# Kernel optimization log

Hardware: AMD Instinct MI355X
Metric: run time of the kernel (lower is better)

## Reference

```python
"""Hybrid bidirectional encoder layer stack (parallel gated branches), applied to two request groups with shared weights.

Each layer: adaLN-modulated RMSNorm -> ONE combined input projection whose columns are partitioned into
  branch A (windowed GQA, +-128 tokens, per-head sink logit, ALiBi): q, k, v, SiLU gate path
  branch B (multi-head latent attention, DeepSeek-V3 style, decoupled rotary key): q latent, kv latent, rotary key, SiLU gate path
  merge gates: one per-channel sigmoid gate (D_MODEL wide) per branch.
Each branch output * silu(gate path) is projected to D_MODEL, the two are merged by the sigmoid gates,
then one output projection; residual add scaled by the adaLN gate. One final RMSNorm.

Inputs:  x_prompt (BATCH, SEQ, D_MODEL), x_sample (DEC_BATCH, DEC_SEQ, D_MODEL),
         c_prompt (BATCH, D_MODEL), c_sample (DEC_BATCH, D_MODEL), weights stacked over DEPTH.
Outputs: (y_prompt (BATCH, SEQ, D_MODEL), y_sample (DEC_BATCH, DEC_SEQ, D_MODEL)).
"""
import jax
import jax.numpy as jnp
from jax import lax

D_MODEL = 1024
BATCH = 4
SEQ = 4096
DEPTH = 1
DEC_BATCH = 2
DEC_SEQ = 16384

HEAD_DIM = 64
A_HEADS = D_MODEL // 128
A_KV_HEADS = 2
A_GROUP = A_HEADS // A_KV_HEADS
A_WIDTH = A_HEADS * HEAD_DIM
A_KV_WIDTH = A_KV_HEADS * HEAD_DIM
WINDOW = 128
BLOCK = 128
B_HEADS = D_MODEL // 128
Q_LORA = 3 * D_MODEL // 8
KV_LORA = D_MODEL // 4
NOPE_DIM = 64
ROPE_DIM = 32
V_DIM = 64
B_WIDTH = B_HEADS * V_DIM
ROPE_THETA = 10000.0
EPS = 1e-6

IN_WIDTHS = (A_WIDTH, A_KV_WIDTH, A_KV_WIDTH, A_WIDTH, Q_LORA, KV_LORA, ROPE_DIM, B_WIDTH, 2 * D_MODEL)
IN_SPLITS = tuple(sum(IN_WIDTHS[: i + 1]) for i in range(len(IN_WIDTHS) - 1))
D_IN = sum(IN_WIDTHS)


def rms_norm(x, gain):
    x32 = x.astype(jnp.float32)
    y = x32 * lax.rsqrt(jnp.mean(x32 * x32, axis=-1, keepdims=True) + EPS)
    return (y * gain.astype(jnp.float32)).astype(x.dtype)


def alibi_slopes(n):
    start = 2.0 ** (-8.0 / n)
    return start ** jnp.arange(1, n + 1, dtype=jnp.float32)


def rope_tables(S, dtype):
    inv = 1.0 / (ROPE_THETA ** (jnp.arange(0, ROPE_DIM, 2, dtype=jnp.float32) / ROPE_DIM))
    ang = jnp.arange(S, dtype=jnp.float32)[:, None] * inv[None, :]
    return jnp.cos(ang).astype(dtype), jnp.sin(ang).astype(dtype)


def apply_rope(x, cos, sin):
    x1, x2 = jnp.split(x, 2, axis=-1)
    return jnp.concatenate([x1 * cos - x2 * sin, x1 * sin + x2 * cos], axis=-1)


def windowed_gqa(q, k, v, sink):
    """Bidirectional banded GQA: |t - s| <= WINDOW, ALiBi penalty, per-head sink logit.
    q (B,S,A_WIDTH), k/v (B,S,A_KV_WIDTH), sink (A_HEADS,) -> (B,S,A_WIDTH)."""
    B, S, _ = q.shape
    nb = S // BLOCK
    q = q.reshape(B, nb, BLOCK, A_KV_HEADS, A_GROUP, HEAD_DIM) * (HEAD_DIM ** -0.5)
    pad = ((0, 0), (BLOCK, BLOCK), (0, 0), (0, 0))
    kp = jnp.pad(k.reshape(B, S, A_KV_HEADS, HEAD_DIM), pad).reshape(B, nb + 2, BLOCK, A_KV_HEADS, HEAD_DIM)
    vp = jnp.pad(v.reshape(B, S, A_KV_HEADS, HEAD_DIM), pad).reshape(B, nb + 2, BLOCK, A_KV_HEADS, HEAD_DIM)
    kb = jnp.concatenate([kp[:, :-2], kp[:, 1:-1], kp[:, 2:]], axis=2)
    vb = jnp.concatenate([vp[:, :-2], vp[:, 1:-1], vp[:, 2:]], axis=2)
    s = jnp.einsum("bnqhgd,bnkhd->bnhgqk", q, kb).astype(jnp.float32)
    qi = jnp.arange(BLOCK)
    kj = jnp.arange(3 * BLOCK)
    rel = kj[None, :] - BLOCK - qi[:, None]
    kpos = jnp.arange(nb)[:, None] * BLOCK - BLOCK + kj[None, :]
    valid = (jnp.abs(rel) <= WINDOW)[None] & ((kpos >= 0) & (kpos < S))[:, None, :]
    dist = jnp.abs(rel).astype(jnp.float32)
    bias = (-alibi_slopes(A_HEADS)[:, None, None] * dist[None]).reshape(A_KV_HEADS, A_GROUP, BLOCK, 3 * BLOCK)
    s = jnp.where(valid[None, :, None, None], s + bias[None, None], -1e30)
    sink_l = sink.astype(jnp.float32).reshape(A_KV_HEADS, A_GROUP)[None, None, :, :, None, None]
    m = jnp.maximum(jnp.max(s, axis=-1, keepdims=True), sink_l)
    p = jnp.exp(s - m)
    denom = jnp.sum(p, axis=-1, keepdims=True) + jnp.exp(sink_l - m)
    p = (p / denom).astype(vb.dtype)
    o = jnp.einsum("bnhgqk,bnkhd->bnqhgd", p, vb)
    return o.reshape(B, S, A_WIDTH)


def mla(cq, ckv, kr, g_q, w_uq, g_kv, w_ukv):
    """Multi-head latent attention, bidirectional, swept over 128-query blocks.
    cq (B,S,Q_LORA), ckv (B,S,KV_LORA), kr (B,S,ROPE_DIM) -> (B,S,B_WIDTH)."""
    B, S, _ = cq.shape
    nb = S // BLOCK
    q = (rms_norm(cq, g_q) @ w_uq).reshape(B, S, B_HEADS, NOPE_DIM + ROPE_DIM)
    q_nope, q_rope = q[..., :NOPE_DIM], q[..., NOPE_DIM:]
    kv = (rms_norm(ckv, g_kv) @ w_ukv).reshape(B, S, B_HEADS, NOPE_DIM + V_DIM)
    k_nope, v = kv[..., :NOPE_DIM], kv[..., NOPE_DIM:]
    cos, sin = rope_tables(S, cq.dtype)
    q_rope = apply_rope(q_rope, cos[:, None, :], sin[:, None, :])
    k_rope = apply_rope(kr, cos, sin)
    scale = (NOPE_DIM + ROPE_DIM) ** -0.5
    q = jnp.concatenate([q_nope, q_rope], axis=-1) * scale
    k = jnp.concatenate([k_nope, jnp.broadcast_to(k_rope[:, :, None, :], (B, S, B_HEADS, ROPE_DIM))], axis=-1)
    qb = q.reshape(B, nb, BLOCK, B_HEADS, NOPE_DIM + ROPE_DIM).transpose(1, 0, 2, 3, 4)

    def attend(q_blk):
        s = jnp.einsum("bqhd,bkhd->bhqk", q_blk, k).astype(jnp.float32)
        p = jax.nn.softmax(s, axis=-1).astype(v.dtype)
        return jnp.einsum("bhqk,bkhd->bqhd", p, v)

    o = lax.map(attend, qb)
    return o.transpose(1, 0, 2, 3, 4).reshape(B, S, B_WIDTH)


def encoder_layer(x, c, w_ada, b_ada, g_norm, w_in, g_q, w_uq, g_kv, w_ukv, sink, w_oa, w_ob, w_out):
    mod = jax.nn.silu(c) @ w_ada + b_ada
    shift, scale, gate_res = jnp.split(mod, 3, axis=-1)
    h = rms_norm(x, g_norm) * (1.0 + scale[:, None, :]) + shift[:, None, :]
    proj = h @ w_in
    qa, ka, va, za, cq, ckv, kr, zb, gm = jnp.split(proj, IN_SPLITS, axis=-1)
    ya = windowed_gqa(qa, ka, va, sink) * jax.nn.silu(za)
    yb = mla(cq, ckv, kr, g_q, w_uq, g_kv, w_ukv) * jax.nn.silu(zb)
    ga, gb = jnp.split(jax.nn.sigmoid(gm), 2, axis=-1)
    merged = ga * (ya @ w_oa) + gb * (yb @ w_ob)
    return x + gate_res[:, None, :] * (merged @ w_out)


def setup_inputs(seed: int = 0) -> dict:
    key = jax.random.key(seed)
    ks = jax.random.split(key, 20)
    f32 = jnp.float32
    nrm = lambda k, shape, s: jax.random.normal(k, shape, f32) * s
    return {
        "x_prompt": nrm(ks[0], (BATCH, SEQ, D_MODEL), 1.0),
        "x_sample": nrm(ks[1], (DEC_BATCH, DEC_SEQ, D_MODEL), 1.0),
        "c_prompt": nrm(ks[2], (BATCH, D_MODEL), 1.0),
        "c_sample": nrm(ks[3], (DEC_BATCH, D_MODEL), 1.0),
        "w_ada": nrm(ks[4], (DEPTH, D_MODEL, 3 * D_MODEL), 0.5 * D_MODEL ** -0.5),
        "b_ada": nrm(ks[5], (DEPTH, 3 * D_MODEL), 0.01),
        "g_norm": 1.0 + nrm(ks[6], (DEPTH, D_MODEL), 0.01),
        "w_in": nrm(ks[7], (DEPTH, D_MODEL, D_IN), D_MODEL ** -0.5),
        "g_q": 1.0 + nrm(ks[8], (DEPTH, Q_LORA), 0.01),
        "w_uq": nrm(ks[9], (DEPTH, Q_LORA, B_HEADS * (NOPE_DIM + ROPE_DIM)), Q_LORA ** -0.5),
        "g_kv": 1.0 + nrm(ks[10], (DEPTH, KV_LORA), 0.01),
        "w_ukv": nrm(ks[11], (DEPTH, KV_LORA, B_HEADS * (NOPE_DIM + V_DIM)), KV_LORA ** -0.5),
        "sink": nrm(ks[12], (DEPTH, A_HEADS), 0.5),
        "w_oa": nrm(ks[13], (DEPTH, A_WIDTH, D_MODEL), A_WIDTH ** -0.5),
        "w_ob": nrm(ks[14], (DEPTH, B_WIDTH, D_MODEL), B_WIDTH ** -0.5),
        "w_out": nrm(ks[15], (DEPTH, D_MODEL, D_MODEL), D_MODEL ** -0.5),
        "g_final": 1.0 + nrm(ks[16], (D_MODEL,), 0.01),
    }


def reference(x_prompt, x_sample, c_prompt, c_sample, w_ada, b_ada, g_norm, w_in, g_q, w_uq, g_kv, w_ukv,
              sink, w_oa, w_ob, w_out, g_final):
    def trunk(x, c):
        for l in range(DEPTH):
            x = encoder_layer(x, c, w_ada[l], b_ada[l], g_norm[l], w_in[l], g_q[l], w_uq[l], g_kv[l], w_ukv[l],
                              sink[l], w_oa[l], w_ob[l], w_out[l])
        return rms_norm(x, g_final)

    y_prompt = trunk(x_prompt, c_prompt)
    y_sample = trunk(x_sample, c_sample)
    return (y_prompt, y_sample)
```

## Files before the change

### kernel.hip

```cpp
#include <hip/hip_runtime.h>
#include <hip/hip_cooperative_groups.h>
#include <cstdio>
#include <cstdint>
namespace cg = cooperative_groups;

#ifndef MK_N_LAUNCHES
#define MK_N_LAUNCHES 1
#endif

constexpr int DM = 1024;
constexpr int NB_P = 4, S_P = 4096, NB_S = 2, S_S = 16384;
constexpr int M_P = NB_P * S_P, M_S = NB_S * S_S, M = M_P + M_S;
constexpr int D_IN = 4512, N_IN = 4608;
constexpr int NBATCH = NB_P + NB_S;
constexpr float EPS = 1e-6f;
constexpr float LOG2E = 1.4426950408889634f;
constexpr float QA_SCALE = 0.125f * LOG2E;
constexpr float QB_SCALE = 0.10206207261596575f * LOG2E;

constexpr size_t MiB = 1u << 20;
constexpr size_t WS_MOD = 0;
constexpr size_t MOD_BYTES = (size_t)NBATCH * 3 * DM * 4;
constexpr size_t WS_KMAX = WS_MOD + MOD_BYTES;
constexpr size_t ZERO_BYTES = MOD_BYTES + 256;
constexpr size_t WS_ROPE = 128 * 1024;
constexpr size_t WS_WIN = WS_ROPE + 2 * MiB;
constexpr size_t WS_WUQ = WS_WIN + (size_t)N_IN * DM * 2;
constexpr size_t WS_WUKV = WS_WUQ + (size_t)768 * 384 * 2;
constexpr size_t WS_WOA = WS_WUKV + (size_t)1024 * 256 * 2;
constexpr size_t WS_WOB = WS_WOA + (size_t)1024 * 512 * 2;
constexpr size_t WS_WOUT = WS_WOB + (size_t)1024 * 512 * 2;
constexpr size_t WS_RSQ = WS_WOUT + (size_t)1024 * 1024 * 2;
constexpr size_t WS_RSKV = WS_RSQ + (size_t)M * 4;
static_assert(WS_RSKV + (size_t)M * 4 <= 20 * MiB, "small region");
constexpr size_t WS_R1 = 20 * MiB;
constexpr size_t WS_R2 = WS_R1 + 96 * MiB;
constexpr size_t WS_R3 = WS_R2 + 72 * MiB;
constexpr size_t WS_R4 = WS_R3 + 96 * MiB;
constexpr size_t WS_KN = WS_R4 + 72 * MiB;
constexpr size_t WS_VB = WS_KN + 48 * MiB;
constexpr size_t WS_KR = WS_VB + 48 * MiB;
constexpr size_t WS_END = WS_KR + 3 * MiB;

typedef unsigned short bf16_t;
typedef short bf16x8 __attribute__((ext_vector_type(8)));
typedef short s16x4 __attribute__((ext_vector_type(4)));
typedef float f32x4 __attribute__((ext_vector_type(4)));
typedef float f32x2 __attribute__((ext_vector_type(2)));
typedef float f32x16 __attribute__((ext_vector_type(16)));
typedef unsigned u32x4 __attribute__((ext_vector_type(4)));
typedef unsigned u32x2 __attribute__((ext_vector_type(2)));
#define LAS __attribute__((address_space(3)))

__device__ __forceinline__ unsigned cvt_pk_bf16(float lo, float hi) { unsigned r; asm volatile("v_cvt_pk_bf16_f32 %0, %1, %2" : "=v"(r) : "v"(lo), "v"(hi)); return r; }
__device__ __forceinline__ float bf_lo(unsigned w) { return __uint_as_float(w << 16); }
__device__ __forceinline__ float bf_hi(unsigned w) { return __uint_as_float(w & 0xffff0000u); }
__device__ __forceinline__ float sigmoidf_fast(float v) { return __builtin_amdgcn_rcpf(1.0f + __builtin_amdgcn_exp2f(-v * LOG2E)); }
__device__ __forceinline__ float wave_sum(float v) {
#pragma unroll
    for (int o = 1; o < 64; o <<= 1) v += __shfl_xor(v, o);
    return v;
}
__device__ __forceinline__ int batch_of_row(int row) { return row < M_P ? (row >> 12) : NB_P + ((row - M_P) >> 14); }
__device__ __forceinline__ int pos_of_row(int row) { return row < M_P ? (row & (S_P - 1)) : ((row - M_P) & (S_S - 1)); }

namespace pg8 {
constexpr int BM = 256, BK = 64, HALF = 128, HTB = HALF * BK * 2, STAGE_BYTES = 8 * HTB, NXCD = 8, WGM = 8;
__host__ __device__ __forceinline__ int lds_byte(int r, int c) { const int st = (r >> 4) * 2 + (c >> 5), rr = r & 15, cc = c & 31, ob = rr * 64 + cc * 2; return st * 1024 + (ob ^ (((ob >> 9) & 1) << 5)); }
__host__ __device__ __forceinline__ void stage_rc(int b, int& R, int& C) { const int st = b / 1024, sb = b % 1024, swz = sb ^ (((sb >> 9) & 1) << 5); R = (st >> 1) * 16 + swz / 64; C = (st & 1) * 32 + (swz % 64) / 2; }
__host__ __device__ __forceinline__ int perm32(int rho) { const int n = rho >> 4, i = rho & 15; return 8 * (i >> 2) + 4 * n + (i & 3); }

struct Unit { int pm, pn; };
struct Gemm { const bf16_t* A; const bf16_t* Bt; int M, N, K, lda; };

struct StaticOrder {
    int nM, nN, nwg, G, c;
    __device__ void init(int M_, int N_, int G_, int c_) { nM = M_ / BM; nN = N_ / BM; nwg = nM * nN; G = G_; c = c_; }
    __device__ bool next(int i, Unit& u) const {
        const long L = (long)i * G + c; if (L >= nwg) return false;
        int wgid = (int)L; { const int q = nwg / NXCD, r = nwg % NXCD, xcd = wgid % NXCD, off = wgid / NXCD; wgid = (xcd < r ? xcd * (q + 1) : r * (q + 1) + (xcd - r) * q) + off; }
        const int nig = WGM * nN, gid = wgid / nig, fm = gid * WGM, gsz = (nM - fm) < WGM ? (nM - fm) : WGM;
        u.pm = fm + ((wgid % nig) % gsz); u.pn = (wgid % nig) / gsz; return true;
    }
};

template <class Epi, int K, int LDA, bool ALIGN_EPI = true>
__device__ __forceinline__ void gemm_phase(LAS unsigned char* lds, const Gemm g, const StaticOrder& S, const Epi& E) {
    int tid = threadIdx.x; asm volatile("" : "+v"(tid));
    const int wid = __builtin_amdgcn_readfirstlane(tid >> 6), lane = tid & 63, wr = wid >> 2, wc = wid & 3, fr = lane & 15, fq = lane >> 4;
    constexpr int nt = K / BK, lda = LDA;
    unsigned voffA[2], voffB[2];
#pragma unroll
    for (int i = 0; i < 2; ++i) { int R, C; stage_rc(tid * 16 + i * 8192, R, C); const int Rb = (R & ~31) + perm32(R & 31);
        voffA[i] = (unsigned)(R * lda + C) * 2u; voffB[i] = (unsigned)(Rb * K + C) * 2u; }
    const size_t kstep = (size_t)(BK * 2);
    const size_t hstepA = (size_t)HALF * lda * 2, tstepA = 2 * hstepA;
    const size_t hstepB = (size_t)HALF * K * 2, tstepB = 2 * hstepB;
    const unsigned ldsw = (unsigned)wid * 1024u;
    const int aoff = lds_byte(wr * 64 + fr, fq * 8), boff = lds_byte(wc * 32 + fr, fq * 8);
#define PG8_SA(b, h) (((b) * 2 + (h)) * HTB)
#define PG8_SB(b, h) ((4 + (b) * 2 + (h)) * HTB)
#define PG8_STAGE(bufoff, gbase, voff) do { _Pragma("unroll") for (int _i = 0; _i < 2; ++_i) \
        __builtin_amdgcn_global_load_lds((const unsigned*)((const char*)(gbase) + (voff)[_i]), (LAS unsigned*)(lds + (bufoff) + ldsw + _i * 8192), 16, 0, 0); } while (0)
#define PG8_LDA(dst, b, h) do { _Pragma("unroll") for (int m = 0; m < 4; ++m) _Pragma("unroll") for (int k = 0; k < 2; ++k) dst[m][k] = *(const LAS bf16x8*)(lds + PG8_SA(b, h) + aoff + m * 2048 + k * 1024); } while (0)
#define PG8_LDB(dst, b, h) do { _Pragma("unroll") for (int n = 0; n < 2; ++n) _Pragma("unroll") for (int k = 0; k < 2; ++k) dst[n][k] = *(const LAS bf16x8*)(lds + PG8_SB(b, h) + boff + n * 2048 + k * 1024); } while (0)
#define PG8_MMA(ai, bj, At, Bt) do { __builtin_amdgcn_s_setprio(1); _Pragma("unroll") for (int m = 0; m < 4; ++m) _Pragma("unroll") for (int n = 0; n < 2; ++n) _Pragma("unroll") for (int k = 0; k < 2; ++k) \
        acc[ai][bj][m][n] = __builtin_amdgcn_mfma_f32_16x16x32_bf16(Bt[n][k], At[m][k], acc[ai][bj][m][n], 0, 0, 0); __builtin_amdgcn_s_setprio(0); } while (0)
// ... 406 lines not shown
    KRD(2);  SBAR(); GAPA3(C0 = MFMA(kf[0],  qr[0], negm), P0[2],  P0[3],  P0[4],  pw0[0] = PKW(P0, 0),  pw0); \
    KRD(3);  SBAR(); GAPA3(C1 = MFMA(kf[1],  qr[0], negm), P0[5],  P0[6],  P0[7],  pw0[1] = PKW(P0, 2),  pw0); \
    KRD(4);  SBAR(); GAPA3(C0 = MFMA(kf[2],  qr[1], C0),   P0[8],  P0[9],  P0[10], pw0[2] = PKW(P0, 4),  pw0); \
    KRD(5);  SBAR(); GAPA3(C1 = MFMA(kf[3],  qr[1], C1),   P0[11], P0[12], P0[13], pw0[3] = PKW(P0, 6),  pw0); \
    KRD(6);  SBAR(); GAPA3(C0 = MFMA(kf[4],  qr[2], C0),   P0[14], P0[15], P1[0],  pw1[0] = PKW(P0, 8),  pw1); \
    KRD(7);  SBAR(); GAPA3(C1 = MFMA(kf[5],  qr[2], C1),   P1[1],  P1[2],  P1[3],  pw1[1] = PKW(P0, 10), pw1); \
    KRD(8);  SBAR(); GAPA3(C0 = MFMA(kf[6],  qr[3], C0),   P1[4],  P1[5],  P1[6],  pw1[2] = PKW(P0, 12), pw1); \
    KRD(9);  SBAR(); GAPA3(C1 = MFMA(kf[7],  qr[3], C1),   P1[7],  P1[8],  P1[9],  pw1[3] = PKW(P0, 14), pw1); \
    KRD(10); SBAR(); GAPA2(C0 = MFMA(kf[8],  qr[4], C0),   P1[10], P1[11], pw2[0] = PKW(P1, 0),  pw2[1] = PKW(P1, 2),  pw2); \
    KRD(11); SBAR(); GAPA2(C1 = MFMA(kf[9],  qr[4], C1),   P1[12], P1[13], pw2[2] = PKW(P1, 4),  pw2[3] = PKW(P1, 6),  pw2); \
    VRD(0);  SBAR(); GAPA2(C0 = MFMA(kf[10], qr[5], C0),   P1[14], P1[15], pw3[0] = PKW(P1, 8),  pw3[1] = PKW(P1, 10), pw3); \
    VRD(4);  SBAR(); GAPA2(C1 = MFMA(kf[11], qr[5], C1),   0.f,    0.f,    pw3[2] = PKW(P1, 12), pw3[3] = PKW(P1, 14), pw3); \
    l_reg += sacc; \
    if (GK) DMA_K((t) + 3, KS((t) + 3)); if (GV) DMA_V((t) + 1, vs_next); \
    SBAR(); \
    VRD(1); SBAR(); GAPB(o[0] = MFMA(PAF(0), VFR(0), o[0]), C0, 0); \
    VRD(5); SBAR(); GAPB(o[1] = MFMA(PAF(0), VFR(4), o[1]), C0, 4); \
    VRD(2); SBAR(); GAPB(o[0] = MFMA(PAF(1), VFR(1), o[0]), C0, 8); \
    VRD(6); SBAR(); GAPB(o[1] = MFMA(PAF(1), VFR(5), o[1]), C0, 12); \
    VRD(3); SBAR(); GAPB(o[0] = MFMA(PAF(2), VFR(2), o[0]), C1, 0); \
    VRD(7); SBAR(); GAPB(o[1] = MFMA(PAF(2), VFR(6), o[1]), C1, 4); \
    if (GL) { kf[0] = kld(kp0 + KS((t) + 1)); kf[1] = kld(kp0 + KS((t) + 1) + 512); } SBAR(); \
                    GAPB(o[0] = MFMA(PAF(3), VFR(3), o[0]), C1, 8); \
                    GAPB(o[1] = MFMA(PAF(3), VFR(7), o[1]), C1, 12); \
    } while (0)
    int t = 1;
    for (; t + 4 < NT; t += 2) {
        STEP(pB0, pB1, pA0, pA1, t, true, true, true);     WAITB(2, 3); ROT();
        STEP(pA0, pA1, pB0, pB1, t + 1, true, true, true); WAITB(2, 3); ROT();
    }
    STEP(pB0, pB1, pA0, pA1, t, false, true, true);      WAIT_BAR(1); ROT();
    STEP(pA0, pA1, pB0, pB1, t + 1, false, true, true);  WAIT_BAR(0); ROT();
    STEP(pB0, pB1, pA0, pA1, t + 2, false, false, false);
    { float sacc = pB0[0] + pB0[1];
#pragma unroll
      for (int r = 2; r < 16; ++r) sacc += pB0[r];
#pragma unroll
      for (int r = 0; r < 16; ++r) sacc += pB1[r];
      l_reg += sacc;
      pw0 = (u32x4){PKW(pB0, 0), PKW(pB0, 2), PKW(pB0, 4), PKW(pB0, 6)}; pw1 = (u32x4){PKW(pB0, 8), PKW(pB0, 10), PKW(pB0, 12), PKW(pB0, 14)};
      pw2 = (u32x4){PKW(pB1, 0), PKW(pB1, 2), PKW(pB1, 4), PKW(pB1, 6)}; pw3 = (u32x4){PKW(pB1, 8), PKW(pB1, 10), PKW(pB1, 12), PKW(pB1, 14)};
      const lds_cptr vp_ = vp0 + vs_cur; VRD(0); VRD(4); VRD(1); VRD(5); VRD(2); VRD(6); VRD(3); VRD(7);
      o[0] = MFMA(PAF(0), VFR(0), o[0]); o[1] = MFMA(PAF(0), VFR(4), o[1]); o[0] = MFMA(PAF(1), VFR(1), o[0]); o[1] = MFMA(PAF(1), VFR(5), o[1]);
      o[0] = MFMA(PAF(2), VFR(2), o[0]); o[1] = MFMA(PAF(2), VFR(6), o[1]); o[0] = MFMA(PAF(3), VFR(3), o[0]); o[1] = MFMA(PAF(3), VFR(7), o[1]); }
    { auto rr = __builtin_amdgcn_permlane32_swap(__float_as_uint(l_reg), __float_as_uint(l_reg), false, false); l_reg = __uint_as_float(rr[0]) + __uint_as_float(rr[1]); }
    if (hi == 0) wsf[32 + r32] = l_reg; asm volatile("s_waitcnt lgkmcnt(0)" ::: "memory");
    bf16_t* stg = (bf16_t*)(lds + LDS_OST) + wid * 2048;
    const bf16_t* Zw = Zu + (size_t)(wid * 32) * 1024; bf16_t* Ow = Ou + (size_t)(wid * 32) * 512;
#pragma unroll
    for (int r = 0; r < 16; ++r) { const int orow = crow(r, hi); const float rl = __builtin_amdgcn_rcpf(wsf[32 + orow]);
#pragma unroll
        for (int d0 = 0; d0 < 2; ++d0) { const float z = __uint_as_float((unsigned)Zw[(size_t)orow * 1024 + d0 * 32 + r32] << 16);
            stg[orow * 64 + d0 * 32 + r32] = (bf16_t)(cvtpk(o[d0][r] * rl * z, 0.f) & 0xffffu); } }
    asm volatile("s_waitcnt lgkmcnt(0)" ::: "memory");
#pragma unroll
    for (int i = 0; i < 4; ++i) { const int row = i * 8 + (lane >> 3), ch = lane & 7; *(u32x4*)(Ow + (size_t)row * 512 + ch * 8) = *(const u32x4*)(stg + row * 64 + ch * 8); }
    asm volatile("s_waitcnt lgkmcnt(0)\n\ts_barrier" ::: "memory");
#undef DMA_K
#undef DMA_V
#undef WAITB
#undef ROT
#undef KS
#undef EX
#undef PKW
#undef PAF
#undef VFR
#undef VRD
#undef KRD
#undef GAPA3
#undef GAPA2
#undef GAPB
#undef STEP
}
#undef SBAR
#undef PIN
#undef MFMA
#undef WAIT_BAR
}

constexpr int NWAVES = 8;
constexpr int LDS_BYTES = 147456;
static_assert(pg8::STAGE_BYTES <= 131072 && att::LDS_BYTES <= 131072 && mla::LDS_BYTES <= 131072, "LDS map");

struct Params { const float* in[17]; float* out; unsigned char* ws; int ph_lo, ph_hi; };

__device__ const double ROPE_INV[16] = {1.0, 0.5623413251903491, 0.31622776601683794, 0.1778279410038923, 0.1, 0.05623413251903491, 0.03162277660168379, 0.01778279410038923,
                                        0.01, 0.005623413251903491, 0.0031622776601683794, 0.0017782794100389228, 0.001, 0.0005623413251903491, 0.00031622776601683794, 0.00017782794100389227};

__device__ __forceinline__ unsigned f2bf(float f) { unsigned u = __builtin_bit_cast(unsigned, f); return (u + 0x7fffu + ((u >> 16) & 1u)) >> 16; }
__device__ __forceinline__ unsigned pk2(float lo, float hi) { return f2bf(lo) | (f2bf(hi) << 16); }

__device__ __forceinline__ int wsrc_col(int kind, int n, float& cs) {
    cs = 1.f;
    if (kind == 0) {
        if (n < 1280) { if (n < 512) cs = QA_SCALE; return n; }
        if (n < 1792) return n - 1280 + 1952;
        if (n < 2432) return n - 1792 + 1280;
        if (n < 2464) { const int j = n - 2432; return 1920 + (j >> 1) + 16 * (j & 1); }
        if (n < 2560) return -1;
        return n - 2560 + 2464;
    } else if (kind == 1) {
        cs = QB_SCALE; const int h = n / 96, d = n % 96;
        if (d < 64) return h * 96 + d;
        const int j = d - 64; return h * 96 + 64 + (j >> 1) + 16 * (j & 1);
    } else if (kind == 2) {
        if (n < 512) return (n >> 6) * 128 + (n & 63);
        const int q = n - 512; return (q >> 6) * 128 + 64 + (q & 63);
    }
    return n;
}
__device__ __forceinline__ void transpose_item(const float* W, int K, int Nsrc, int Ndst, int kind, const float* kgain, bf16_t* WT, LAS float* scr, int item, int lane) {
    const int nblk = Ndst / 32, kb = item / nblk, nb = item % nblk, k0 = 64 * kb, n0 = 32 * nb;
    float cs; const int src = wsrc_col(kind, n0 + (lane & 31), cs);
#pragma unroll 8
    for (int i = 0; i < 32; ++i) { const int kk = 2 * i + (lane >> 5); float v = 0.f;
        if (src >= 0) { v = W[(size_t)(k0 + kk) * Nsrc + src] * cs; if (kgain) v *= kgain[k0 + kk]; }
        scr[kk * 33 + (lane & 31)] = v; }
    asm volatile("s_waitcnt lgkmcnt(0)" ::: "memory");
    const int c = lane & 7;
#pragma unroll
    for (int j = 0; j < 4; ++j) { const int n = (lane >> 3) + 8 * j; const LAS float* s = scr + (8 * c) * 33 + n;
        u32x4 o; o.x = pk2(s[0 * 33], s[1 * 33]); o.y = pk2(s[2 * 33], s[3 * 33]); o.z = pk2(s[4 * 33], s[5 * 33]); o.w = pk2(s[6 * 33], s[7 * 33]);
        *(u32x4*)(WT + (size_t)(n0 + n) * K + k0 + 8 * c) = o; }
    asm volatile("s_waitcnt lgkmcnt(0)" ::: "memory");
}

__global__ void __launch_bounds__(NWAVES * 64, 2) mk_fwd(Params p) {
    extern __shared__ __attribute__((aligned(16))) unsigned char lds[];
    cg::grid_group grid = cg::this_grid();
    const int G = gridDim.x, bx = blockIdx.x;
    const int vcu = (G % 8 == 0) ? (bx % 8) * (G / 8) + bx / 8 : bx;
    const int NGW = G * NWAVES;
    typedef const __attribute__((address_space(4))) Params* KP;
    const KP PP = (KP)__builtin_amdgcn_kernarg_segment_ptr();
#define PHASE_PTRS() KP q_ = PP; asm volatile("" : "+s"(q_)); unsigned char* ws = q_->ws; (void)ws; \
    const float *x_p = q_->in[0], *x_s = q_->in[1], *c_p = q_->in[2], *c_s = q_->in[3], *w_ada = q_->in[4], *b_ada = q_->in[5], *g_norm = q_->in[6], *w_in = q_->in[7], *g_q = q_->in[8], *w_uq = q_->in[9], \
                *g_kv = q_->in[10], *w_ukv = q_->in[11], *sink = q_->in[12], *w_oa = q_->in[13], *w_ob = q_->in[14], *w_out = q_->in[15], *g_final = q_->in[16]; float* outp = q_->out; \
    (void)x_p; (void)x_s; (void)c_p; (void)c_s; (void)w_ada; (void)b_ada; (void)g_norm; (void)w_in; (void)g_q; (void)w_uq; (void)g_kv; (void)w_ukv; (void)sink; (void)w_oa; (void)w_ob; (void)w_out; (void)g_final; (void)outp; \
    int tid = threadIdx.x; asm volatile("" : "+v"(tid)); const int lane = tid & 63, wave = __builtin_amdgcn_readfirstlane(tid >> 6), gw = vcu * NWAVES + wave; (void)lane; (void)wave; (void)gw; \
    float* mod = (float*)(ws + WS_MOD); f32x2* rope = (f32x2*)(ws + WS_ROPE); (void)mod; (void)rope; \
    bf16_t *Win_t = (bf16_t*)(ws + WS_WIN), *Wuq_t = (bf16_t*)(ws + WS_WUQ), *Wukv_t = (bf16_t*)(ws + WS_WUKV), *Woa_t = (bf16_t*)(ws + WS_WOA), *Wob_t = (bf16_t*)(ws + WS_WOB), *Wout_t = (bf16_t*)(ws + WS_WOUT); \
    (void)Win_t; (void)Wuq_t; (void)Wukv_t; (void)Woa_t; (void)Wob_t; (void)Wout_t; \
    float *RSQ = (float*)(ws + WS_RSQ), *RSKV = (float*)(ws + WS_RSKV); (void)RSQ; (void)RSKV; \
    bf16_t *HB = (bf16_t*)(ws + WS_R1), *YA = (bf16_t*)(ws + WS_R1), *YB = (bf16_t*)(ws + WS_R1 + 48 * MiB); (void)HB; (void)YA; (void)YB; \
    bf16_t *PA = (bf16_t*)(ws + WS_R2), *QB = (bf16_t*)(ws + WS_R2); (void)PA; (void)QB; \
    bf16_t *PZ = (bf16_t*)(ws + WS_R3), *TM = (bf16_t*)(ws + WS_R3); (void)PZ; (void)TM; \
    bf16_t *PC = (bf16_t*)(ws + WS_R4), *KN = (bf16_t*)(ws + WS_KN), *VB = (bf16_t*)(ws + WS_VB), *KR = (bf16_t*)(ws + WS_KR); (void)PC; (void)KN; (void)VB; (void)KR; \
    bf16_t* PG = (bf16_t*)outp; (void)PG;
    const int lo = p.ph_lo, hi = p.ph_hi;
#ifndef PH_MASK
#define PH_MASK 0x3ff
#endif
#define IN(k) (((PH_MASK >> (k)) & 1) && lo <= (k) && (k) < hi)
#define SEAM(k) do { if (IN(k) && IN((k) + 1)) grid.sync(); } while (0)
#ifndef REP_MASK
#define REP_MASK 0
#endif
#define REPS(k) (1 + ((REP_MASK >> (k)) & 1))
#define REPSYNC() do { if (rep_) grid.sync(); } while (0)

    if (IN(0)) { PHASE_PTRS();
        LAS float* scr = (LAS float*)((LAS unsigned char*)lds + wave * 16384);
        constexpr int I_IN = (DM / 64) * (N_IN / 32), I_UQ = (384 / 64) * (768 / 32), I_UKV = (256 / 64) * (1024 / 32), I_OA = (512 / 64) * (1024 / 32), I_OUT = (1024 / 64) * (1024 / 32);
        constexpr int NITEMS = I_IN + I_UQ + I_UKV + 2 * I_OA + I_OUT;
        for (int it = gw; it < NITEMS; it += NGW) {
            int r = it;
            if (r < I_IN) { transpose_item(w_in, DM, D_IN, N_IN, 0, nullptr, Win_t, scr, r, lane); continue; } r -= I_IN;
            if (r < I_UQ) { transpose_item(w_uq, 384, 768, 768, 1, g_q, Wuq_t, scr, r, lane); continue; } r -= I_UQ;
            if (r < I_UKV) { transpose_item(w_ukv, 256, 1024, 1024, 2, g_kv, Wukv_t, scr, r, lane); continue; } r -= I_UKV;
            if (r < I_OA) { transpose_item(w_oa, 512, 1024, 1024, 3, nullptr, Woa_t, scr, r, lane); continue; } r -= I_OA;
            if (r < I_OA) { transpose_item(w_ob, 512, 1024, 1024, 3, nullptr, Wob_t, scr, r, lane); continue; } r -= I_OA;
            transpose_item(w_out, 1024, 1024, 1024, 3, nullptr, Wout_t, scr, r, lane);
        }
        for (int it = gw; it < 16 * 48; it += NGW) { const int ks = it / 48, cgp = it % 48, col = cgp * 64 + lane; float a[NBATCH];
#pragma unroll
            for (int b = 0; b < NBATCH; ++b) a[b] = 0.f;
            for (int k = ks * 64; k < ks * 64 + 64; ++k) { const float w = w_ada[(size_t)k * 3 * DM + col];
#pragma unroll
                for (int b = 0; b < NBATCH; ++b) { const float c = (b < NB_P) ? c_p[b * DM + k] : c_s[(b - NB_P) * DM + k]; a[b] += c * sigmoidf_fast(c) * w; } }
#pragma unroll
            for (int b = 0; b < NBATCH; ++b) atomicAdd(mod + b * 3 * DM + col, a[b]);
        }
        for (int e = gw * 64 + lane; e < S_S * 16; e += NGW * 64) { const int pos = e >> 4, i = e & 15;
            const double ang = (double)pos * ROPE_INV[i]; const double n = rint(ang * 0.6366197723675814);
            const double r = (ang - n * 1.5707963267948966) - n * 6.123233995736766e-17; const double r2 = r * r;
            const double sn = r * (1.0 + r2 * (-1.0 / 6 + r2 * (1.0 / 120 + r2 * (-1.0 / 5040 + r2 * (1.0 / 362880 + r2 * (-1.0 / 39916800 + r2 * (1.0 / 6227020800.0)))))));
            const double cn = 1.0 + r2 * (-0.5 + r2 * (1.0 / 24 + r2 * (-1.0 / 720 + r2 * (1.0 / 40320 + r2 * (-1.0 / 3628800 + r2 * (1.0 / 479001600.0))))));
            const int q = (int)((long long)n & 3); double cs_, sn_;
            if (q == 0) { cs_ = cn; sn_ = sn; } else if (q == 1) { cs_ = -sn; sn_ = cn; } else if (q == 2) { cs_ = -cn; sn_ = -sn; } else { cs_ = sn; sn_ = -cn; }
            rope[e] = (f32x2){(float)cs_, (float)sn_}; }
    }
    SEAM(0);
    for (int rep_ = 0; rep_ < REPS(1); ++rep_) { REPSYNC();
    if (IN(1)) { PHASE_PTRS();
        constexpr int RPW = 24;
        for (int base = gw * RPW; base < M; base += NGW * RPW) {
            int cb = -1; f32x4 ga[4], sh[4];
            for (int row = base; row < base + RPW && row < M; row += 2) {
                const int b = batch_of_row(row);
                if (b != cb) { cb = b;
#pragma unroll
                    for (int j = 0; j < 4; ++j) { const int c = 4 * lane + 256 * j;
                        const f32x4 sc = *(const f32x4*)(mod + b * 3 * DM + DM + c) + *(const f32x4*)(b_ada + DM + c);
                        sh[j] = *(const f32x4*)(mod + b * 3 * DM + c) + *(const f32x4*)(b_ada + c);
                        ga[j] = *(const f32x4*)(g_norm + c) * (sc + 1.0f); } }
                const float* xr = row < M_P ? x_p + (size_t)row * DM : x_s + (size_t)(row - M_P) * DM;
                f32x4 v[2][4]; float s0 = 0.f, s1 = 0.f;
#pragma unroll
                for (int j = 0; j < 4; ++j) { v[0][j] = *(const f32x4*)(xr + 4 * lane + 256 * j); v[1][j] = *(const f32x4*)(xr + DM + 4 * lane + 256 * j); }
#pragma unroll
                for (int j = 0; j < 4; ++j) { s0 += (v[0][j].x * v[0][j].x + v[0][j].y * v[0][j].y) + (v[0][j].z * v[0][j].z + v[0][j].w * v[0][j].w);
                                              s1 += (v[1][j].x * v[1][j].x + v[1][j].y * v[1][j].y) + (v[1][j].z * v[1][j].z + v[1][j].w * v[1][j].w); }
                const float r0 = 1.0f / sqrtf(wave_sum(s0) * (1.f / DM) + EPS), r1 = 1.0f / sqrtf(wave_sum(s1) * (1.f / DM) + EPS);
#pragma unroll
                for (int j = 0; j < 4; ++j) { const f32x4 h0 = v[0][j] * r0 * ga[j] + sh[j], h1 = v[1][j] * r1 * ga[j] + sh[j]; u32x2 w0, w1;
                    w0.x = cvt_pk_bf16(h0.x, h0.y); w0.y = cvt_pk_bf16(h0.z, h0.w); w1.x = cvt_pk_bf16(h1.x, h1.y); w1.y = cvt_pk_bf16(h1.z, h1.w);
                    *(u32x2*)(HB + (size_t)row * DM + 4 * lane + 256 * j) = w0; *(u32x2*)(HB + (size_t)(row + 1) * DM + 4 * lane + 256 * j) = w1; }
            }
        }
    }
    }
    SEAM(1);
    for (int rep_ = 0; rep_ < REPS(2); ++rep_) { REPSYNC();
    if (IN(2)) { PHASE_PTRS();
        pg8::Gemm g{HB, Win_t, M, N_IN, DM, DM}; pg8::StaticOrder S; S.init(M, N_IN, G, bx);
        pg8::EpiProj E{PA, PZ, PC, PG};
        pg8::gemm_phase<pg8::EpiProj, 1024, 1024>((LAS unsigned char*)lds, g, S, E);
    }
    }
    SEAM(2);
    for (int rep_ = 0; rep_ < REPS(3); ++rep_) { REPSYNC();
    if (IN(3)) { PHASE_PTRS();
        for (int row = gw; row < M; row += NGW) {
            const bf16_t* pr = PC + (size_t)row * 768;
            const u32x4 a = *(const u32x4*)(pr + lane * 8); u32x4 b = (u32x4){0u, 0u, 0u, 0u};
            if (lane < 20) b = *(const u32x4*)(pr + 512 + lane * 8);
            float sa = 0.f, sb = 0.f;
#pragma unroll
            for (int e = 0; e < 4; ++e) { const float l0 = bf_lo(a[e]), h0 = bf_hi(a[e]); sa += l0 * l0 + h0 * h0; }
            if (lane < 16) {
#pragma unroll
                for (int e = 0; e < 4; ++e) { const float l0 = bf_lo(b[e]), h0 = bf_hi(b[e]); sb += l0 * l0 + h0 * h0; } }
            float sq = (lane < 48) ? sa : 0.f, skv = (lane < 48) ? 0.f : sa; skv += sb;
            sq = wave_sum(sq); skv = wave_sum(skv);
            if (lane == 0) { RSQ[row] = 1.0f / sqrtf(sq * (1.f / 384.f) + EPS); RSKV[row] = 1.0f / sqrtf(skv * (1.f / 256.f) + EPS); }
            if (lane >= 16 && lane < 20) { const int i0 = (lane - 16) * 4; const f32x4* tp = (const f32x4*)(rope + (size_t)pos_of_row(row) * 16 + i0); const f32x4 c0 = tp[0], c1 = tp[1];
                const float x0 = bf_lo(b.x), y0 = bf_hi(b.x), x1 = bf_lo(b.y), y1 = bf_hi(b.y), x2 = bf_lo(b.z), y2 = bf_hi(b.z), x3 = bf_lo(b.w), y3 = bf_hi(b.w);
                u32x4 w; w.x = cvt_pk_bf16(x0 * c0[0] - y0 * c0[1], x0 * c0[1] + y0 * c0[0]); w.y = cvt_pk_bf16(x1 * c0[2] - y1 * c0[3], x1 * c0[3] + y1 * c0[2]);
                w.z = cvt_pk_bf16(x2 * c1[0] - y2 * c1[1], x2 * c1[1] + y2 * c1[0]); w.w = cvt_pk_bf16(x3 * c1[2] - y3 * c1[3], x3 * c1[3] + y3 * c1[2]);
                *(u32x4*)(KR + (size_t)row * 32 + (lane - 16) * 8) = w; }
        }
        for (int U = vcu; U < (M / 256) * 8; U += G) { const int rb = U >> 3, h = U & 7, kvh = h >> 2; const int row0 = rb * 256;
            const int S = row0 < M_P ? S_P : S_S; const int qpos0 = pos_of_row(row0); const int seq0 = row0 - qpos0;
            const int ks = qpos0 - 128 < 0 ? 0 : qpos0 - 128, ke = qpos0 + 384 > S ? S : qpos0 + 384;
            const float slope2 = exp2f(-(float)(h + 1)) * LOG2E, sink2 = sink[h] * LOG2E;
            att::attn_unit<64, true>(PA + (size_t)row0 * 768 + h * 64, 768, PA + (size_t)seq0 * 768 + 512 + kvh * 64, 768, nullptr, PA + (size_t)seq0 * 768 + 640 + kvh * 64, 768,
                                     PZ + (size_t)row0 * 1024 + h * 64, 1024, YA + (size_t)row0 * 512 + h * 64, 512, ks / 64, (ke - ks) / 64, qpos0, slope2, sink2, (char*)lds);
        }
    }
    }
    SEAM(3);
    for (int rep_ = 0; rep_ < REPS(4); ++rep_) { REPSYNC();
    if (IN(4)) { PHASE_PTRS();
#ifndef NO_Q
        { pg8::Gemm g{PC, Wuq_t, M, 768, 384, 768}; pg8::StaticOrder S; S.init(M, 768, G, bx); pg8::EpiQ E{QB, RSQ, rope};
          pg8::gemm_phase<pg8::EpiQ, 384, 768>((LAS unsigned char*)lds, g, S, E); }
#endif
#ifndef NO_KV
        { pg8::Gemm g{PC + 384, Wukv_t, M, 1024, 256, 768}; pg8::StaticOrder S; S.init(M, 1024, G, bx); pg8::EpiKV E{KN, VB, RSKV};
          pg8::gemm_phase<pg8::EpiKV, 256, 768>((LAS unsigned char*)lds, g, S, E); }
#endif
    }
    }
    SEAM(4);
    for (int rep_ = 0; rep_ < REPS(5); ++rep_) { REPSYNC();
    if (IN(5)) { PHASE_PTRS();
        { unsigned* KMAX = (unsigned*)(ws + WS_KMAX); constexpr int RPW = 24;
          for (int base = gw * RPW; base < M; base += NGW * RPW) { int cb = -1; float mx = 0.f;
            for (int row = base; row < base + RPW && row < M; ++row) { const int b = batch_of_row(row);
                if (b != cb) { if (cb >= 0 && (lane & 7) == 0) atomicMax(KMAX + cb * 8 + (lane >> 3), __float_as_uint(mx)); cb = b; mx = 0.f; }
                const u32x4 a = *(const u32x4*)(KN + (size_t)row * 512 + lane * 8); const u32x4 r4 = *(const u32x4*)(KR + (size_t)row * 32 + (lane & 3) * 8);
                float sn = 0.f, sr = 0.f;
#pragma unroll
                for (int e = 0; e < 4; ++e) { const float l0 = bf_lo(a[e]), h0 = bf_hi(a[e]), l1 = bf_lo(r4[e]), h1 = bf_hi(r4[e]); sn += l0 * l0 + h0 * h0; sr += l1 * l1 + h1 * h1; }
                sn += __shfl_xor(sn, 1); sn += __shfl_xor(sn, 2); sn += __shfl_xor(sn, 4); sr += __shfl_xor(sr, 1); sr += __shfl_xor(sr, 2);
                mx = fmaxf(mx, sn + sr); }
            if (cb >= 0 && (lane & 7) == 0) atomicMax(KMAX + cb * 8 + (lane >> 3), __float_as_uint(mx)); }
        }
        grid.sync();
        for (int U = vcu; U < 1536; U += G) {
            int row0, seq0, S, h, b;
            if (U < 1024) { const int i = U >> 8, v = U & 255, xcd = v >> 5, c = v & 31; const int bh = 2 * xcd + (i >> 1), qb = (i & 1) * 32 + c; b = bh >> 3; h = bh & 7;
                S = S_S; seq0 = M_P + b * S_S; row0 = seq0 + qb * 256; b += NB_P; }
            else { const int U2 = U - 1024; const int j = U2 >> 8, v = U2 & 255, xcd = v >> 5, c = v & 31; const int bh = 4 * xcd + 2 * j + (c >> 4), qb = c & 15; b = bh >> 3; h = bh & 7;
                S = S_P; seq0 = b * S_P; row0 = seq0 + qb * 256; }
            const float kmax = sqrtf(__uint_as_float(__hip_atomic_load((unsigned*)(ws + WS_KMAX) + b * 8 + h, __ATOMIC_RELAXED, __HIP_MEMORY_SCOPE_AGENT)));
            mla::mla_unit(QB + (size_t)row0 * 768 + h * 96, KN + (size_t)seq0 * 512 + h * 64, KR + (size_t)seq0 * 32, VB + (size_t)seq0 * 512 + h * 64,
                          PZ + (size_t)row0 * 1024 + 512 + h * 64, YB + (size_t)row0 * 512 + h * 64, S / 64, kmax, (char*)lds);
        }
    }
    }
    SEAM(5);
    for (int rep_ = 0; rep_ < REPS(6); ++rep_) { REPSYNC();
    if (IN(6)) { PHASE_PTRS(); pg8::Gemm g{YA, Woa_t, M, 1024, 512, 512}; pg8::StaticOrder S; S.init(M, 1024, G, bx); pg8::EpiGate<true> E{TM, PG, 0};
        pg8::gemm_phase<pg8::EpiGate<true>, 512, 512>((LAS unsigned char*)lds, g, S, E); }
    SEAM(6);
    if (IN(7)) { PHASE_PTRS(); pg8::Gemm g{YB, Wob_t, M, 1024, 512, 512}; pg8::StaticOrder S; S.init(M, 1024, G, bx); pg8::EpiGate<false> E{TM, PG, 1024};
        pg8::gemm_phase<pg8::EpiGate<false>, 512, 512>((LAS unsigned char*)lds, g, S, E); }
    SEAM(7);
    }
    for (int rep_ = 0; rep_ < REPS(8); ++rep_) { REPSYNC();
    if (IN(8)) { PHASE_PTRS(); pg8::Gemm g{TM, Wout_t, M, 1024, 1024, 1024}; pg8::StaticOrder S; S.init(M, 1024, G, bx); pg8::EpiOut E{x_p, x_s, outp, mod, b_ada};
        pg8::gemm_phase<pg8::EpiOut, 1024, 1024>((LAS unsigned char*)lds, g, S, E); }
    SEAM(8);
    if (IN(9)) { PHASE_PTRS();
        f32x4 gf[4];
#pragma unroll
        for (int j = 0; j < 4; ++j) gf[j] = *(const f32x4*)(g_final + 4 * lane + 256 * j);
        for (int row = 2 * gw; row < M; row += 2 * NGW) { float* orow = outp + (size_t)row * DM; f32x4 v[2][4]; float s0 = 0.f, s1 = 0.f;
#pragma unroll
            for (int j = 0; j < 4; ++j) { v[0][j] = *(const f32x4*)(orow + 4 * lane + 256 * j); v[1][j] = *(const f32x4*)(orow + DM + 4 * lane + 256 * j); }
#pragma unroll
            for (int j = 0; j < 4; ++j) { s0 += (v[0][j].x * v[0][j].x + v[0][j].y * v[0][j].y) + (v[0][j].z * v[0][j].z + v[0][j].w * v[0][j].w);
                                          s1 += (v[1][j].x * v[1][j].x + v[1][j].y * v[1][j].y) + (v[1][j].z * v[1][j].z + v[1][j].w * v[1][j].w); }
            const float r0 = 1.0f / sqrtf(wave_sum(s0) * (1.f / DM) + EPS), r1 = 1.0f / sqrtf(wave_sum(s1) * (1.f / DM) + EPS);
#pragma unroll
            for (int j = 0; j < 4; ++j) { *(f32x4*)(orow + 4 * lane + 256 * j) = v[0][j] * r0 * gf[j]; *(f32x4*)(orow + DM + 4 * lane + 256 * j) = v[1][j] * r1 * gf[j]; }
        }
    }
    }
#undef IN
#undef SEAM
#undef PHASE_PTRS
}

extern "C" void kernel_launch(void* const* d_in, const int* in_sizes, int n_in, void* d_out, int out_size, void* d_ws, size_t ws_size, hipStream_t stream) {
    static int grid = 0;
    if (grid == 0) {
        if (n_in != 17 || out_size != M * DM || ws_size < WS_END) { fprintf(stderr, "kernel_launch: unexpected shapes: n_in %d out %d ws %zu (need %zu)\n", n_in, out_size, ws_size, (size_t)WS_END); grid = -1; return; }
        int dev = 0, cus = 0, per_cu = 0;
        hipGetDevice(&dev); hipDeviceGetAttribute(&cus, hipDeviceAttributeMultiprocessorCount, dev);
        if (hipFuncSetAttribute((const void*)mk_fwd, hipFuncAttributeMaxDynamicSharedMemorySize, LDS_BYTES) != hipSuccess) { fprintf(stderr, "kernel_launch: hipFuncSetAttribute failed\n"); grid = -1; return; }
        if (hipOccupancyMaxActiveBlocksPerMultiprocessor(&per_cu, (const void*)mk_fwd, NWAVES * 64, LDS_BYTES) != hipSuccess || per_cu < 1) { fprintf(stderr, "kernel_launch: occupancy query says %d\n", per_cu); per_cu = 1; }
        (void)hipGetLastError();
        grid = cus;
    }
    if (grid < 0) return;
    hipMemsetAsync((char*)d_ws + WS_MOD, 0, ZERO_BYTES, stream);
    Params p{};
    for (int i = 0; i < 17; ++i) p.in[i] = (const float*)d_in[i];
    p.out = (float*)d_out; p.ws = (unsigned char*)d_ws;
#if MK_N_LAUNCHES == 1
    p.ph_lo = 0; p.ph_hi = 10;
    void* args[] = {&p};
    hipError_t e = hipLaunchCooperativeKernel((const void*)mk_fwd, dim3(grid), dim3(NWAVES * 64), args, LDS_BYTES, stream);
    if (e != hipSuccess) fprintf(stderr, "cooperative launch failed: %s (grid %d)\n", hipGetErrorString(e), grid);
#else
    for (int ph = 0; ph < 10; ++ph) { p.ph_lo = ph; p.ph_hi = ph + 1; hipLaunchKernelGGL(mk_fwd, dim3(grid), dim3(NWAVES * 64), LDS_BYTES, stream, p); }
#endif
}
```

Before: 2.975 ms.

## Replace cooperative grid.sync with hierarchical per-XCD atomic barrier

Adds a two-level software grid barrier. Blocks first arrive on a per-XCD counter, then one representative per XCD arrives on a top-level counter, with generation words for release. It replaces grid.sync at every phase seam after the first and inside the MLA phase, aiming to cut cross-die atomic traffic and barrier latency. The barrier counters live in the zeroed workspace, which grows to 128 KiB. It adds a spin timeout fallback and relies on correct fence semantics and on every block being co-resident.

```diff
diff --git a/kernel.hip b/kernel.hip
--- a/kernel.hip
+++ b/kernel.hip
@@ -22,7 +22,8 @@
 constexpr size_t WS_MOD = 0;
 constexpr size_t MOD_BYTES = (size_t)NBATCH * 3 * DM * 4;
 constexpr size_t WS_KMAX = WS_MOD + MOD_BYTES;
-constexpr size_t ZERO_BYTES = MOD_BYTES + 256;
+constexpr size_t WS_BAR = 80 * 1024;
+constexpr size_t ZERO_BYTES = 128 * 1024;
 constexpr size_t WS_ROPE = 128 * 1024;
 constexpr size_t WS_WIN = WS_ROPE + 2 * MiB;
 constexpr size_t WS_WUQ = WS_WIN + (size_t)N_IN * DM * 2;
@@ -595,6 +596,68 @@
 constexpr int LDS_BYTES = 147456;
 static_assert(pg8::STAGE_BYTES <= 131072 && att::LDS_BYTES <= 131072 && mla::LDS_BYTES <= 131072, "LDS map");
 
+
+#define XB_TMO      128
+#define XB_XCNT(j)  (256  + 64 * (j))
+#define XB_XSUB(j)  (1280 + 64 * (j))
+#define XB_XGEN(j)  (2304 + 64 * (j))
+#define XB_TOP      3328
+#define XB_TOPGEN   3392
+#define XCD_BAR_WORDS 3456
+#define XB_SPIN_CAP (1u << 18)
+__device__ __forceinline__ unsigned xb_ld(unsigned* p)              { return __hip_atomic_load(p, __ATOMIC_RELAXED, __HIP_MEMORY_SCOPE_AGENT); }
+__device__ __forceinline__ unsigned xb_add(unsigned* p, unsigned v) { return __hip_atomic_fetch_add(p, v, __ATOMIC_RELAXED, __HIP_MEMORY_SCOPE_AGENT); }
+__device__ __forceinline__ unsigned xb_xcc_id() { return (unsigned)__builtin_amdgcn_s_getreg((3 << 11) | 20) & 0xFu; }
+#define XB_SPIN(cond, bar) do { unsigned _sp = 0; while (cond) { __builtin_amdgcn_s_sleep(1); \
+    if ((++_sp & 255u) == 0u) { if (xb_ld(&(bar)[XB_TMO])) break; if (_sp > XB_SPIN_CAP) { atomicAdd(&(bar)[XB_TMO], 1u); break; } } } } while (0)
+struct XcdBarrier { unsigned* bar; unsigned x; volatile LAS unsigned* st; };
+__device__ __forceinline__ XcdBarrier xcd_barrier_post(unsigned* bar, volatile LAS unsigned* st) {
+    XcdBarrier b; b.bar = bar; b.x = xb_xcc_id(); b.st = st;
+    if (threadIdx.x == 0) (void)xb_add(&bar[XB_XCNT(b.x)], 1u);
+    return b;
+}
+__device__ __forceinline__ void xcd_barrier_complete(unsigned* bar, unsigned x, unsigned& nloc, unsigned& nx) {
+    const unsigned G = gridDim.x * gridDim.y * gridDim.z;
+    unsigned sum, cnt, mine, sp = 0u;
+    for (;;) {
+        sum = 0u; cnt = 0u; mine = 0u;
+#pragma unroll
+        for (unsigned j = 0; j < 16; ++j) { const unsigned c = xb_ld(&bar[XB_XCNT(j)]); sum += c; cnt += (c > 0u) ? 1u : 0u; mine = (j == x) ? c : mine; }
+        if (sum == G) break;
+        __builtin_amdgcn_s_sleep(1);
+        if ((++sp & 255u) == 0u) { if (xb_ld(&bar[XB_TMO])) break; if (sp > XB_SPIN_CAP) { atomicAdd(&bar[XB_TMO], 1u); break; } }
+    }
+    nloc = mine > 0u ? mine : 1u; nx = cnt > 0u ? cnt : 1u;
+}
+__device__ __forceinline__ void xcd_barrier(const XcdBarrier& b) {
+    asm volatile("s_waitcnt vmcnt(0)" ::: "memory");
+    __syncthreads();
+    if (threadIdx.x == 0) {
+        unsigned* bar = b.bar;
+        __builtin_amdgcn_s_waitcnt(0);
+        unsigned nloc = b.st[0], nx = b.st[1];
+        if (nloc == 0u) { xcd_barrier_complete(bar, b.x, nloc, nx); b.st[0] = nloc; b.st[1] = nx; }
+        const unsigned old = xb_add(&bar[XB_XSUB(b.x)], 1u);
+        const unsigned gen = old / nloc;
+        if (old + 1u == (gen + 1u) * nloc) {
+            __builtin_amdgcn_fence(__ATOMIC_RELEASE, "agent");
+            asm volatile("s_waitcnt vmcnt(0)" ::: "memory");
+            const unsigned og = xb_add(&bar[XB_TOP], 1u);
+            const unsigned tg = og / nx;
+            if (og + 1u == (tg + 1u) * nx) xb_add(&bar[XB_TOPGEN], 1u);
+            else XB_SPIN(xb_ld(&bar[XB_TOPGEN]) == tg, bar);
+            __builtin_amdgcn_fence(__ATOMIC_ACQUIRE, "agent");
+            xb_add(&bar[XB_XGEN(b.x)], 1u);
+            asm volatile("s_waitcnt vmcnt(0)" ::: "memory");
+        } else {
+            XB_SPIN(xb_ld(&bar[XB_XGEN(b.x)]) == gen, bar);
+            __builtin_amdgcn_fence(__ATOMIC_ACQUIRE, "agent");
+            asm volatile("s_waitcnt vmcnt(0)" ::: "memory");
+        }
+    }
+    __syncthreads();
+}
+
 struct Params { const float* in[17]; float* out; unsigned char* ws; int ph_lo, ph_hi; };
 
 __device__ const double ROPE_INV[16] = {1.0, 0.5623413251903491, 0.31622776601683794, 0.1778279410038923, 0.1, 0.05623413251903491, 0.03162277660168379, 0.01778279410038923,
@@ -641,6 +704,10 @@
 __global__ void __launch_bounds__(NWAVES * 64, 2) mk_fwd(Params p) {
     extern __shared__ __attribute__((aligned(16))) unsigned char lds[];
     cg::grid_group grid = cg::this_grid();
+    volatile LAS unsigned* bst = (volatile LAS unsigned*)((LAS unsigned char*)lds + LDS_BYTES - 64);
+    if (threadIdx.x < 16) bst[threadIdx.x] = 0u;
+    __syncthreads();
+    const XcdBarrier xbar = xcd_barrier_post((unsigned*)(p.ws + WS_BAR), bst);
     const int G = gridDim.x, bx = blockIdx.x;
     const int vcu = (G % 8 == 0) ? (bx % 8) * (G / 8) + bx / 8 : bx;
     const int NGW = G * NWAVES;
@@ -665,12 +732,13 @@
 #define PH_MASK 0x3ff
 #endif
 #define IN(k) (((PH_MASK >> (k)) & 1) && lo <= (k) && (k) < hi)
-#define SEAM(k) do { if (IN(k) && IN((k) + 1)) grid.sync(); } while (0)
+#define GBAR() xcd_barrier(xbar)
+#define SEAM(k) do { if (IN(k) && IN((k) + 1)) { if ((k) == 0) grid.sync(); else GBAR(); } } while (0)
 #ifndef REP_MASK
 #define REP_MASK 0
 #endif
 #define REPS(k) (1 + ((REP_MASK >> (k)) & 1))
-#define REPSYNC() do { if (rep_) grid.sync(); } while (0)
+#define REPSYNC() do { if (rep_) GBAR(); } while (0)
 
     if (IN(0)) { PHASE_PTRS();
         LAS float* scr = (LAS float*)((LAS unsigned char*)lds + wave * 16384);
@@ -800,7 +868,7 @@
                 mx = fmaxf(mx, sn + sr); }
             if (cb >= 0 && (lane & 7) == 0) atomicMax(KMAX + cb * 8 + (lane >> 3), __float_as_uint(mx)); }
         }
-        grid.sync();
+        GBAR();
         for (int U = vcu; U < 1536; U += G) {
             int row0, seq0, S, h, b;
             if (U < 1024) { const int i = U >> 8, v = U & 255, xcd = v >> 5, c = v & 31; const int bh = 2 * xcd + (i >> 1), qb = (i & 1) * 32 + c; b = bh >> 3; h = bh & 7;
```

Result: faster. 2.859 ms (-3.9%).
